# Kernel optimization log

Measured on AMD Instinct MI355X. Metric: run time of the kernel, lower is better.

Reference implementation:

```python
import math
import jax
import jax.numpy as jnp
from jax import lax
import numpy as np

D_MODEL = 1024
BATCH = 2
SEQ = 8192
DEPTH = 4

D_MIX = D_MODEL
W_GROUP = D_MIX // 4
D_FF = 2816
NORM_EPS = 1e-6
GROUP_NORM_EPS = 1e-5
CONV_W = 4

GLA_HEADS = 4
GLA_DK = W_GROUP // 2
GLA_DV = W_GROUP
GLA_HK = GLA_DK // GLA_HEADS
GLA_HV = GLA_DV // GLA_HEADS
GLA_RANK = 16
GLA_GATE_NORM = 16.0
GLA_CHUNK = 64
GLA_COLS = 2 * GLA_DK + 2 * GLA_DV + GLA_RANK

LRU_WIDTH = W_GROUP
LRU_BLOCKS = 4
LRU_BS = LRU_WIDTH // LRU_BLOCKS
LRU_C = 8.0
LRU_COLS = 2 * LRU_WIDTH

RW_WIDTH = W_GROUP
RW_HEADS = 4
RW_HS = RW_WIDTH // RW_HEADS
RW_W_RANK = 16
RW_A_RANK = 16
RW_V_RANK = 8
RW_G_RANK = 32
RW_DECAY_SCALE = math.exp(-0.5)
RW_GN_EPS = 64e-5
RW_COLS = 3 * RW_WIDTH + RW_W_RANK + RW_A_RANK + RW_G_RANK

SSD_DINNER = W_GROUP
SSD_HEADDIM = 64
SSD_HEADS = SSD_DINNER // SSD_HEADDIM
SSD_GROUPS = 2
SSD_DSTATE = 128
SSD_CHUNK = 128
SSD_CONV_DIM = SSD_DINNER + 2 * SSD_GROUPS * SSD_DSTATE
SSD_COLS = SSD_DINNER + SSD_CONV_DIM + SSD_HEADS

N_IN = GLA_COLS + LRU_COLS + RW_COLS + SSD_COLS


def split_cols(p, widths):
    offsets = [int(o) for o in np.cumsum(widths)[:-1]]
    return jnp.split(p, offsets, axis=-1)


def rmsnorm(x, w, eps=NORM_EPS):
    xf = x.astype(jnp.float32)
    y = xf * lax.rsqrt(jnp.mean(xf * xf, axis=-1, keepdims=True) + eps)
    return (y * w.astype(jnp.float32)).astype(x.dtype)


def swiglu(x, w_gate, w_up, w_down):
    return (jax.nn.silu(x @ w_gate) * (x @ w_up)) @ w_down


def causal_conv(x, w, b):
    k_w, ch = w.shape
    y = lax.conv_general_dilated(
        x, w[:, None, :].astype(x.dtype), window_strides=(1,), padding=[(k_w - 1, 0)],
        dimension_numbers=("NWC", "WIO", "NWC"), feature_group_count=ch)
    return y + b.astype(x.dtype)


def token_shift(x):
    return jnp.pad(x[:, :-1], ((0, 0), (1, 0), (0, 0)))


def gla_chunked(q, k, v, log_a):
    bsz, seq, heads, dk = q.shape
    dv = v.shape[-1]
    n_chunks = seq // GLA_CHUNK

    def chunks(t):
        return t.astype(jnp.float32).reshape(bsz, n_chunks, GLA_CHUNK, heads, t.shape[-1])

    q, k, v, log_a = chunks(q), chunks(k), chunks(v), chunks(log_a)
    b = jnp.cumsum(log_a, axis=2)
    b_last = b[:, :, -1:]
    q_dec = q * jnp.exp(b)
    k_dec = k * jnp.exp(-b)
    causal = jnp.tril(jnp.ones((GLA_CHUNK, GLA_CHUNK), dtype=bool))
    scores = jnp.where(causal, jnp.einsum("bnihd,bnjhd->bnhij", q_dec, k_dec), 0.0)
    o_intra = jnp.einsum("bnhij,bnjhv->bnihv", scores, v)
    kv_chunk = jnp.einsum("bnjhd,bnjhv->nbhdv", k * jnp.exp(b_last - b), v)
    decay_chunk = jnp.exp(jnp.moveaxis(b_last[:, :, 0], 1, 0))

    def step(state, inp):
        dec, kv = inp
        return dec[..., None] * state + kv, state

    _, s_prev = lax.scan(step, jnp.zeros((bsz, heads, dk, dv), jnp.float32), (decay_chunk, kv_chunk))
    o_inter = jnp.einsum("bnihd,nbhdv->bnihv", q_dec, s_prev)
    return (o_intra + o_inter).reshape(bsz, seq, heads, dv)


def gla_group(p, alpha_up, alpha_bias, norm_w):
    bsz, seq, _ = p.shape
    q, k, v, g, stem = split_cols(p, (GLA_DK, GLA_DK, GLA_DV, GLA_DV, GLA_RANK))
    log_a = jax.nn.log_sigmoid((stem @ alpha_up + alpha_bias).astype(jnp.float32)) / GLA_GATE_NORM
    heads_k = lambda t: t.reshape(bsz, seq, GLA_HEADS, GLA_HK)
    o = gla_chunked(heads_k(q) * (GLA_HK ** -0.5), heads_k(k),
                    v.reshape(bsz, seq, GLA_HEADS, GLA_HV), heads_k(log_a))
    o = rmsnorm(o, norm_w, GROUP_NORM_EPS).reshape(bsz, seq, GLA_DV).astype(p.dtype)
    return o * jax.nn.silu(g)


def _linear_recurrence_combine(left, right):
    a_l, b_l = left
    a_r, b_r = right
    return a_l * a_r, a_r * b_l + b_r


def rglru_group(p, conv_w, conv_b, w_a, b_a, w_x, b_x, lam):
    bsz, seq, _ = p.shape
    xb, gate = split_cols(p, (LRU_WIDTH, LRU_WIDTH))
    xb = causal_conv(xb, conv_w, conv_b)
    xblk = xb.reshape(bsz, seq, LRU_BLOCKS, LRU_BS)
    r = jax.nn.sigmoid(jnp.einsum("bsnk,nkj->bsnj", xblk, w_a).reshape(bsz, seq, LRU_WIDTH) + b_a)
    i = jax.nn.sigmoid(jnp.einsum("bsnk,nkj->bsnj", xblk, w_x).reshape(bsz, seq, LRU_WIDTH) + b_x)
    log_a = -LRU_C * r.astype(jnp.float32) * jax.nn.softplus(-lam.astype(jnp.float32))
    a = jnp.exp(log_a)
    u = jnp.sqrt(-jnp.expm1(2.0 * log_a)) * (i * xb).astype(jnp.float32)
    _, h = lax.associative_scan(_linear_recurrence_combine, (a, u), axis=1)
    return h.astype(p.dtype) * jax.nn.gelu(gate)


def rwkv7_scan(r, w, k, v, a, b):
    bsz, _, heads, n = r.shape
    xs = tuple(jnp.moveaxis(t, 1, 0) for t in (r, w, k, v, a, b))

    def step(state, inp):
        r_t, w_t, k_t, v_t, a_t, b_t = inp
        sa = jnp.einsum("bhvk,bhk->bhv", state, a_t)
        state = (state * w_t[:, :, None, :] + sa[..., None] * b_t[:, :, None, :]
                 + v_t[..., None] * k_t[:, :, None, :])
        return state, jnp.einsum("bhvk,bhk->bhv", state, r_t)

    _, y = lax.scan(step, jnp.zeros((bsz, heads, n, n), jnp.float32), xs)
    return jnp.moveaxis(y, 0, 1)


def rwkv7_group(p, mu, w0, w2, a0, a2, g2, k_k, k_a, r_k, gn_w, gn_b, v_first, v_mix):
    bsz, seq, _ = p.shape
    p = p + (token_shift(p) - p) * mu
    r, k, v, s_w, s_a, s_g = split_cols(p, (RW_WIDTH, RW_WIDTH, RW_WIDTH, RW_W_RANK, RW_A_RANK, RW_G_RANK))
    log_w = -RW_DECAY_SCALE * jax.nn.sigmoid((w0 + jnp.tanh(s_w) @ w2).astype(jnp.float32))
    a = jax.nn.sigmoid(a0 + s_a @ a2)
    g = jax.nn.sigmoid(s_g) @ g2
    if v_mix is not None:
        v0, v1, v2 = v_mix
        v = v + (v_first - v) * jax.nn.sigmoid(v0 + (v @ v1) @ v2)
    heads = lambda t: t.astype(jnp.float32).reshape(bsz, seq, RW_HEADS, RW_HS)
    kk = heads(k * k_k)
    kk = kk / jnp.maximum(jnp.sqrt(jnp.sum(kk * kk, axis=-1, keepdims=True)), 1e-12)
    k = k * (1.0 + (a - 1.0) * k_a)
    rh, kh, vh, ah = heads(r), heads(k), heads(v), heads(a)
    y = rwkv7_scan(rh, heads(jnp.exp(log_w)), kh, vh, -kk, kk * ah)
    mean = jnp.mean(y, axis=-1, keepdims=True)
    var = jnp.mean(jnp.square(y - mean), axis=-1, keepdims=True)
    y = ((y - mean) * lax.rsqrt(var + RW_GN_EPS)).reshape(bsz, seq, RW_WIDTH) * gn_w + gn_b
    bonus = jnp.sum(rh * kh * r_k.astype(jnp.float32), axis=-1, keepdims=True) * vh
    y = (y + bonus.reshape(bsz, seq, RW_WIDTH)).astype(p.dtype) * g
    return y, v


def ssd_chunked(x, d_a, b_in, c_in):
    bsz, seq, heads, hp = x.shape
    groups, n = b_in.shape[2], b_in.shape[3]
    rep = heads // groups
    nc = seq // SSD_CHUNK
    x = x.reshape(bsz, nc, SSD_CHUNK, groups, rep, hp)
    d_a = d_a.reshape(bsz, nc, SSD_CHUNK, groups, rep)
    b_in = b_in.astype(jnp.float32).reshape(bsz, nc, SSD_CHUNK, groups, n)
    c_in = c_in.astype(jnp.float32).reshape(bsz, nc, SSD_CHUNK, groups, n)
    cs = jnp.cumsum(d_a, axis=2)
    seg = cs[:, :, :, None] - cs[:, :, None, :]
    causal = jnp.tril(jnp.ones((SSD_CHUNK, SSD_CHUNK), dtype=bool))[:, :, None, None]
    decay = jnp.exp(jnp.where(causal, seg, -jnp.inf))
    cb = jnp.einsum("bclgn,bcsgn->bclsg", c_in, b_in)
    y_diag = jnp.einsum("bclsgr,bcsgrp->bclgrp", cb[..., None] * decay, x)
    cs_last = cs[:, :, -1]
    x_to_end = x * jnp.exp(cs_last[:, :, None] - cs)[..., None]
    states = jnp.einsum("bcsgn,bcsgrp->cbgrpn", b_in, x_to_end)

    def step(h, inp):
        dec, st = inp
        return dec[..., None, None] * h + st, h

    _, h_prev = lax.scan(step, jnp.zeros((bsz, groups, rep, hp, n), jnp.float32),
                         (jnp.moveaxis(jnp.exp(cs_last), 1, 0), states))
    y_off = jnp.einsum("bclgn,cbgrpn->bclgrp", c_in, h_prev) * jnp.exp(cs)[..., None]
    return (y_diag + y_off).reshape(bsz, seq, heads, hp)


def mamba2_group(p, conv_w, conv_b, dt_bias, a_log, d_skip, norm_w):
    bsz, seq, _ = p.shape
    z, xbc, dt = split_cols(p, (SSD_DINNER, SSD_CONV_DIM, SSD_HEADS))
    xbc = jax.nn.silu(causal_conv(xbc, conv_w, conv_b))
    xs, b_in, c_in = split_cols(xbc, (SSD_DINNER, SSD_GROUPS * SSD_DSTATE, SSD_GROUPS * SSD_DSTATE))
    dt = jax.nn.softplus(dt.astype(jnp.float32) + dt_bias.astype(jnp.float32))
    a = -jnp.exp(a_log.astype(jnp.float32))
    xh = xs.astype(jnp.float32).reshape(bsz, seq, SSD_HEADS, SSD_HEADDIM)
    grp = lambda t: t.reshape(bsz, seq, SSD_GROUPS, SSD_DSTATE)
    y = ssd_chunked(xh * dt[..., None], dt * a, grp(b_in), grp(c_in))
    y = y + d_skip.astype(jnp.float32)[:, None] * xh
    y = y.reshape(bsz, seq, SSD_DINNER) * jax.nn.silu(z.astype(jnp.float32))
    gsz = SSD_DINNER // SSD_GROUPS
    y = rmsnorm(y.reshape(bsz, seq, SSD_GROUPS, gsz), norm_w.reshape(SSD_GROUPS, gsz), GROUP_NORM_EPS)
    return y.reshape(bsz, seq, SSD_DINNER).astype(p.dtype)


def setup_inputs(seed: int = 0) -> dict:
    key = jax.random.key(seed)
    keys = jax.random.split(key, 64)
    counter = [0]

    def nk():
        k = keys[counter[0]]
        counter[0] += 1
        return k

    def nrm(shape, scale):
        return jax.random.normal(nk(), shape, jnp.float32) * scale

    def gain(shape):
        return 1.0 + nrm(shape, 0.02)

    def unif(shape, lo, hi):
        return jax.random.uniform(nk(), shape, jnp.float32, lo, hi)

    L = DEPTH
    lru_s = unif((L, LRU_WIDTH), 0.9, 0.999) ** (1.0 / LRU_C)
    dt0 = jnp.exp(unif((L, SSD_HEADS), math.log(1e-3), math.log(1e-1)))
# ... rest of the reference not shown
```

## Files before the change

kernel.hip:

```cpp
#include <hip/hip_runtime.h>
#include <hip/hip_cooperative_groups.h>
#include <cstdio>
#include <cstdint>
namespace cg = cooperative_groups;
namespace pg8 {
#define PG8_LAS __attribute__((address_space(3)))
typedef unsigned short bf16_t;
typedef short bf16x8 __attribute__((ext_vector_type(8)));
typedef float f32x4 __attribute__((ext_vector_type(4)));
typedef unsigned u32x4 __attribute__((ext_vector_type(4)));
constexpr int BM = 256, BK = 64, HALF = 128, HTB = HALF * BK * 2  , STAGE_BYTES = 8 * HTB, NXCD = 8, WGM = 8;

__host__ __device__ __forceinline__ int lds_byte(int r, int c) { const int st = (r >> 4) * 2 + (c >> 5), rr = r & 15, cc = c & 31, ob = rr * 64 + cc * 2; return st * 1024 + (ob ^ (((ob >> 9) & 1) << 5)); }
__host__ __device__ __forceinline__ void stage_rc(int b, int& R, int& C) { const int st = b / 1024, sb = b % 1024, swz = sb ^ (((sb >> 9) & 1) << 5); R = (st >> 1) * 16 + swz / 64; C = (st & 1) * 32 + (swz % 64) / 2; }
__host__ __device__ __forceinline__ int perm32(int rho) { const int n = rho >> 4, i = rho & 15; return 8 * (i >> 2) + 4 * n + (i & 3); }

struct Unit { int pm, pn; };
struct Gemm { const bf16_t* A; const bf16_t* Bt; int M, N, K; };

struct StaticOrder {
    int nM, nN, nwg, G, c;
    __host__ __device__ void init(int M, int N, int G_, int c_) { nM = M / BM; nN = N / BM; nwg = nM * nN; G = G_; c = c_; }
    __host__ __device__ bool next(int i, Unit& u) const {
        const long L = (long)i * G + c; if (L >= nwg) return false;
// ... 109 lines not shown
#pragma unroll
                    for (int n = 0; n < 2; ++n) acc[a][b][m][n] = (f32x4){0.f, 0.f, 0.f, 0.f};
        cur = nxt; cA = nA; cB = nB; ++ui;
        if constexpr (ALIGN_EPI) { if (wr == 1) PG8_BAR; }
    }
    PG8_WAIT_V(0);
    if constexpr (!ALIGN_EPI) { if (wr == 0) PG8_BAR; }
    PG8_BAR;
    if constexpr (Epi::AFTER_DRAIN) { E.fused(acc, cur, wr, wc, fr, fq, lds, wid, lane); S.done(cur); }
#undef PG8_SA
#undef PG8_SB
#undef PG8_STAGE
#undef PG8_LDA
#undef PG8_LDB
#undef PG8_MMA
#undef PG8_WAIT_V
#undef PG8_WAIT_L
#undef PG8_BAR
#undef PG8_SCHED
}
}
#define LAS __attribute__((address_space(3)))
typedef unsigned short bf16;
typedef float f4 __attribute__((ext_vector_type(4)));
typedef float f2 __attribute__((ext_vector_type(2)));
#define LO2(v) __builtin_shufflevector(v, v, 0, 1)
#define HI2(v) __builtin_shufflevector(v, v, 2, 3)
typedef unsigned u2 __attribute__((ext_vector_type(2)));
typedef unsigned u4 __attribute__((ext_vector_type(4)));
using pg8::f32x4;

constexpr int M = 16384, D = 1024, FF = 2816, NIN = 3156, NINP = 3328, NL = 4, SEQ = 8192;
constexpr int LDS_BYTES = 147456;
constexpr size_t HM = 524288;
constexpr size_t WS_WGU1 = 0, WS_WD1 = 22 * HM, WS_WIN = 33 * HM, WS_WOUT = 46 * HM, WS_WGU2 = 50 * HM, WS_WD2 = 72 * HM;
constexpr size_t MiB = 1048576;
constexpr size_t WS_XB = 42 * MiB;
constexpr size_t WS_OGLA = WS_XB, WS_YRW = WS_XB + 8 * MiB, WS_YSSD = WS_XB + 16 * MiB;
constexpr size_t WS_Y = 74 * MiB;
constexpr size_t WS_PROJ = 106 * MiB;
constexpr size_t WS_VFIRST = 210 * MiB;
constexpr size_t WS_SS = 226 * MiB;
constexpr size_t WS_RWR = 227 * MiB, WS_RWK = 235 * MiB, WS_RWV = 243 * MiB, WS_RWKK = 251 * MiB, WS_RWB = 259 * MiB;
constexpr size_t WS_RWW = 267 * MiB;
constexpr size_t WS_RWG = 283 * MiB;
constexpr size_t WS_RWBON = 291 * MiB;
constexpr size_t WS_XBC = 292 * MiB;
constexpr size_t WS_DT = 316 * MiB, WS_DEC = 317 * MiB;
constexpr size_t WS_LRA = 318 * MiB, WS_LRH = 334 * MiB;
constexpr size_t WS_SEGA = 350 * MiB, WS_SEGH = 351 * MiB, WS_CARRY = 352 * MiB;
constexpr int NCH = 32, CHL = SEQ / NCH;
constexpr size_t WS_RWP = 353 * MiB, WS_RWU = 357 * MiB;
constexpr size_t WS_GLU = 361 * MiB, WS_GLD = 363 * MiB;
constexpr size_t WS_SSU = 364 * MiB, WS_SSD = 372 * MiB;
constexpr size_t WS_CTL = 373 * MiB;
constexpr size_t WS_END = 374 * MiB;

constexpr int PC_GQ = 0, PC_GK = 128, PC_GV = 256, PC_GG = 512, PC_GSTEM = 768, PC_LX = 784, PC_LG = 1040, PC_RW = 1296, PC_SZ = 2128, PC_SXBC = 2384, PC_SDT = 3152;

__device__ __forceinline__ float bf2f(bf16 v) { return __uint_as_float((unsigned)v << 16); }
__device__ __forceinline__ float bflo(unsigned w) { return __uint_as_float(w << 16); }
__device__ __forceinline__ float bfhi(unsigned w) { return __uint_as_float(w & 0xffff0000u); }
__device__ __forceinline__ unsigned pk2(float lo, float hi) { return pg8::cvt_pk_bf16(lo, hi); }
__device__ __forceinline__ float sigmoidf_(float x) { return 1.f / (1.f + __expf(-x)); }
__device__ __forceinline__ float siluf_(float x) { return x / (1.f + __expf(-x)); }
__device__ __forceinline__ float tanhf_(float x) { return 1.f - 2.f / (1.f + __expf(2.f * x)); }
__device__ __forceinline__ float softplusf_(float x) { return fmaxf(x, 0.f) + log1pf(__expf(-fabsf(x))); }
__device__ __forceinline__ float gelu_tanh(float x) { const float u = 0.7978845608028654f * (x + 0.044715f * x * x * x); return 0.5f * x * (1.f + tanhf_(u)); }
__device__ __forceinline__ float wave_sum(float v) {
#pragma unroll
    for (int o = 1; o < 64; o <<= 1) v += __shfl_xor(v, o);
    return v;
}
__device__ __forceinline__ float dpp_mov(float x, const int ctrl_sel) {
    const int v = __builtin_bit_cast(int, x); int r;
    if (ctrl_sel == 0) r = __builtin_amdgcn_update_dpp(0, v, 0xB1, 0xF, 0xF, true);
    else if (ctrl_sel == 1) r = __builtin_amdgcn_update_dpp(0, v, 0x4E, 0xF, 0xF, true);
    else r = __builtin_amdgcn_update_dpp(0, v, 0x141, 0xF, 0xF, true);
    return __builtin_bit_cast(float, r);
}
__device__ __forceinline__ float red8(float x) { x += dpp_mov(x, 0); x += dpp_mov(x, 1); x += dpp_mov(x, 2); return x; }
__device__ __forceinline__ float rstd_row(const float* ss, int row) { const f4 p = *(const f4*)(ss + (size_t)row * 4); return rsqrtf(((p.x + p.y) + (p.z + p.w)) * (1.f / 1024.f) + 1e-6f); }

__device__ __forceinline__ void lds_barrier() { asm volatile("s_waitcnt lgkmcnt(0)" ::: "memory"); __builtin_amdgcn_s_barrier(); asm volatile("" ::: "memory"); }
struct EpiGU {
    static constexpr bool PERM = true, AFTER_DRAIN = true;
    bf16* H; const float* ss;
    __device__ __forceinline__ void fused(f32x4 (&acc)[2][2][4][2], const pg8::Unit& u, int wr, int wc, int fr, int fq, LAS unsigned char* lds, int wid, int lane) const {
#pragma unroll
        for (int ai = 0; ai < 2; ++ai)
#pragma unroll
            for (int m = 0; m < 4; ++m) {
                const int row = u.pm * 256 + ai * 128 + wr * 64 + m * 16 + fr; const float rs = rstd_row(ss, row);
                float hv[8];
#pragma unroll
                for (int n = 0; n < 2; ++n)
#pragma unroll
                    for (int e = 0; e < 4; ++e) { const float g = acc[ai][0][m][n][e] * rs, up = acc[ai][1][m][n][e] * rs; hv[n * 4 + e] = siluf_(g) * up; }
                u4 w; w.x = pk2(hv[0], hv[1]); w.y = pk2(hv[2], hv[3]); w.z = pk2(hv[4], hv[5]); w.w = pk2(hv[6], hv[7]);
                *(u4*)(H + (size_t)row * FF + u.pn * 128 + wc * 32 + 8 * fq) = w;
                asm volatile("" ::: "memory");
            }
    }
};
struct EpiProj {
    static constexpr bool PERM = true, AFTER_DRAIN = true;
    bf16* O; const float* ss;
    __device__ __forceinline__ void fused(f32x4 (&acc)[2][2][4][2], const pg8::Unit& u, int wr, int wc, int fr, int fq, LAS unsigned char* lds, int wid, int lane) const {
#pragma unroll
// ... 162 lines not shown
}
__device__ __forceinline__ void prep_lru(const float* const* in, unsigned char* ws, int l, int item, LAS unsigned char* lds, int tid) {
    const bf16* PROJ = (const bf16*)(ws + WS_PROJ); LAS float* X = (LAS float*)lds; LAS float* G = X + 32 * 256;
    const int t0 = item * 32; const float* cw = in[11] + l * 4 * 256; const float* cb = in[12] + l * 256;
#pragma unroll
    for (int it = 0; it < 2; ++it) { const int idx = tid + it * 512, t = idx >> 5, cv = idx & 31, tok = t0 + t, pos = tok & (SEQ - 1);
        f4 a0 = *(const f4*)(cb + cv * 8), a1 = *(const f4*)(cb + cv * 8 + 4);
#pragma unroll
        for (int k = 0; k < 4; ++k) { u4 x = (u4){0u, 0u, 0u, 0u}; if (pos - 3 + k >= 0) x = *(const u4*)(PROJ + (size_t)(tok - 3 + k) * NINP + PC_LX + cv * 8);
            const f4 w0 = *(const f4*)(cw + k * 256 + cv * 8), w1 = *(const f4*)(cw + k * 256 + cv * 8 + 4);
            a0 += w0 * (f4){bflo(x.x), bfhi(x.x), bflo(x.y), bfhi(x.y)}; a1 += w1 * (f4){bflo(x.z), bfhi(x.z), bflo(x.w), bfhi(x.w)}; }
        *(LAS f4*)(X + t * 256 + cv * 8) = a0; *(LAS f4*)(X + t * 256 + cv * 8 + 4) = a1; }
    __syncthreads();
    const int gsel = tid >> 8, c = tid & 255, blk = c >> 6, j = c & 63;
    { const float* pw = (gsel ? in[15] : in[13]) + (size_t)l * 16384 + blk * 4096 + j; const float bias = (gsel ? in[16] : in[14])[l * 256 + c];
#pragma unroll 1
      for (int kh = 0; kh < 2; ++kh) { float wv[32];
#pragma unroll
          for (int k = 0; k < 32; ++k) wv[k] = pw[(kh * 32 + k) * 64];
#pragma unroll 1
          for (int t = 0; t < 32; ++t) { const LAS f4* xr = (const LAS f4*)(X + t * 256 + blk * 64 + kh * 32); float d0 = 0.f, d1 = 0.f;
#pragma unroll
              for (int k4 = 0; k4 < 8; k4 += 2) { const f4 v = xr[k4], w = xr[k4 + 1];
                  d0 += v.x * wv[4 * k4] + v.y * wv[4 * k4 + 1] + v.z * wv[4 * k4 + 2] + v.w * wv[4 * k4 + 3];
                  d1 += w.x * wv[4 * k4 + 4] + w.y * wv[4 * k4 + 5] + w.z * wv[4 * k4 + 6] + w.w * wv[4 * k4 + 7]; }
              LAS float* gp = G + (gsel * 32 + t) * 256 + c;
              if (kh == 0) *gp = d0 + d1; else *gp = sigmoidf_(*gp + d0 + d1 + bias); } } }
    __syncthreads();
    { const float sp = softplusf_(-in[17][l * 256 + c]);
#pragma unroll 4
      for (int tt = 0; tt < 16; ++tt) { const int t = gsel * 16 + tt; const float r = G[t * 256 + c], ig = G[(32 + t) * 256 + c], la = -8.f * r * sp, av = __expf(la), u = sqrtf(fmaxf(1.f - av * av, 0.f)) * (ig * X[t * 256 + c]);
          G[t * 256 + c] = av; G[(32 + t) * 256 + c] = u; } }
    __syncthreads();
    if (tid < 256) { float h = 0.f, A = 1.f; float* LRA = (float*)(ws + WS_LRA); float* LRH = (float*)(ws + WS_LRH);
#pragma unroll 4
        for (int t = 0; t < 32; ++t) { const float av = G[t * 256 + c], u = G[(32 + t) * 256 + c];
            h = av * h + u; A *= av; const size_t o = (size_t)(t0 + t) * 256 + c; LRA[o] = A; LRH[o] = h; }
        ((float*)(ws + WS_SEGA))[item * 256 + c] = A; ((float*)(ws + WS_SEGH))[item * 256 + c] = h; }
    __syncthreads();
}
__device__ __forceinline__ void prep_ssd(const float* const* in, unsigned char* ws, int l, int item, int tid) {
    const bf16* PROJ = (const bf16*)(ws + WS_PROJ);
    const int t0 = item * 32; const float* cw = in[32] + l * 4 * 768; const float* cb = in[33] + l * 768;
#pragma unroll 2
    for (int it = 0; it < 6; ++it) { const int idx = tid + it * 512, t = idx / 96, cv = idx - t * 96, tok = t0 + t, pos = tok & (SEQ - 1);
        f4 a0 = *(const f4*)(cb + cv * 8), a1 = *(const f4*)(cb + cv * 8 + 4);
#pragma unroll
        for (int k = 0; k < 4; ++k) { u4 x = (u4){0u, 0u, 0u, 0u}; if (pos - 3 + k >= 0) x = *(const u4*)(PROJ + (size_t)(tok - 3 + k) * NINP + PC_SXBC + cv * 8);
            const f4 w0 = *(const f4*)(cw + k * 768 + cv * 8), w1 = *(const f4*)(cw + k * 768 + cv * 8 + 4);
            a0 += w0 * (f4){bflo(x.x), bfhi(x.x), bflo(x.y), bfhi(x.y)}; a1 += w1 * (f4){bflo(x.z), bfhi(x.z), bflo(x.w), bfhi(x.w)}; }
        u4 o; o.x = pk2(siluf_(a0.x), siluf_(a0.y)); o.y = pk2(siluf_(a0.z), siluf_(a0.w)); o.z = pk2(siluf_(a1.x), siluf_(a1.y)); o.w = pk2(siluf_(a1.z), siluf_(a1.w));
        *(u4*)((bf16*)(ws + WS_XBC) + (size_t)tok * 768 + cv * 8) = o; }
    if (tid < 128) { const int t = tid >> 2, hh = tid & 3, tok = t0 + t; const float dt = softplusf_(bf2f(PROJ[(size_t)tok * NINP + PC_SDT + hh]) + in[34][l * 4 + hh]);
        ((float*)(ws + WS_DT))[tok * 4 + hh] = dt; ((float*)(ws + WS_DEC))[tok * 4 + hh] = __expf(-dt * __expf(in[35][l * 4 + hh])); }
}
__device__ __forceinline__ void prep_rw(const float* const* in, unsigned char* ws, int l, int item, LAS unsigned char* lds, int tid) {
    const bf16* PROJ = (const bf16*)(ws + WS_PROJ); LAS float* P = (LAS float*)lds; LAS float* VV = (LAS float*)(lds + 32 * 832 * 4);
    const int t0 = item * 32; const float* mu = in[18] + l * 832;
    LAS float* V1 = VV + 256;
#pragma unroll
    for (int it = 0; it < 7; ++it) { const int idx = tid + it * 512; if (idx < 3328) { const int t = idx / 104, cv = idx - t * 104, tok = t0 + t;
        const bf16* pc = PROJ + (size_t)tok * NINP + PC_RW + cv * 8; const u4 cur = *(const u4*)pc; u4 prv = (u4){0u, 0u, 0u, 0u}; if (tok & (SEQ - 1)) prv = *(const u4*)(pc - NINP);
        const f4 m0 = *(const f4*)(mu + cv * 8), m1 = *(const f4*)(mu + cv * 8 + 4);
        const f4 c0 = (f4){bflo(cur.x), bfhi(cur.x), bflo(cur.y), bfhi(cur.y)}, c1 = (f4){bflo(cur.z), bfhi(cur.z), bflo(cur.w), bfhi(cur.w)};
        const f4 p0 = (f4){bflo(prv.x), bfhi(prv.x), bflo(prv.y), bfhi(prv.y)}, p1 = (f4){bflo(prv.z), bfhi(prv.z), bflo(prv.w), bfhi(prv.w)};
        f4 v0 = c0 + (p0 - c0) * m0, v1 = c1 + (p1 - c1) * m1;
        if (cv == 96 || cv == 97) { v0 = (f4){tanhf_(v0.x), tanhf_(v0.y), tanhf_(v0.z), tanhf_(v0.w)}; v1 = (f4){tanhf_(v1.x), tanhf_(v1.y), tanhf_(v1.z), tanhf_(v1.w)}; }
        else if (cv >= 100) { v0 = (f4){sigmoidf_(v0.x), sigmoidf_(v0.y), sigmoidf_(v0.z), sigmoidf_(v0.w)}; v1 = (f4){sigmoidf_(v1.x), sigmoidf_(v1.y), sigmoidf_(v1.z), sigmoidf_(v1.w)}; }
        *(LAS f4*)(P + t * 832 + cv * 8) = v0; *(LAS f4*)(P + t * 832 + cv * 8 + 4) = v1; } }
    if (l > 0) *(LAS f4*)(V1 + tid * 4) = *(const f4*)(in[25] + (size_t)(l - 1) * 2048 + tid * 4);
    __syncthreads();
    if (l > 0 && tid < 256) { const int t = tid >> 3, j = tid & 7; float s = 0.f;
#pragma unroll 4
        for (int c4 = 0; c4 < 64; ++c4) { const f4 pv = *(const LAS f4*)(P + t * 832 + 512 + 4 * c4); s += pv.x * V1[(4 * c4) * 8 + j] + pv.y * V1[(4 * c4 + 1) * 8 + j] + pv.z * V1[(4 * c4 + 2) * 8 + j] + pv.w * V1[(4 * c4 + 3) * 8 + j]; }
        VV[t * 8 + j] = s; }
    __syncthreads();
    const int half = tid >> 8, c = tid & 255, hh = c >> 6, lane = tid & 63;
    float zw[16], za[16], gg[16], zv[16];
    { const float w0 = in[19][l * 256 + c], a0 = in[21][l * 256 + c], v0 = l > 0 ? in[24][(l - 1) * 256 + c] : 0.f;
#pragma unroll
      for (int tt = 0; tt < 16; ++tt) { zw[tt] = w0; za[tt] = a0; gg[tt] = 0.f; zv[tt] = v0; } }
    const LAS float* ph = P + half * 16 * 832;
    { const float* w2p = in[20] + (size_t)l * 4096 + c; const float* a2p = in[22] + (size_t)l * 4096 + c;
#pragma unroll 1
      for (int j4 = 0; j4 < 4; ++j4) { const float wa = w2p[(4 * j4) * 256], wb = w2p[(4 * j4 + 1) * 256], wc_ = w2p[(4 * j4 + 2) * 256], wd_ = w2p[(4 * j4 + 3) * 256];
          const float aa = a2p[(4 * j4) * 256], ab = a2p[(4 * j4 + 1) * 256], ac = a2p[(4 * j4 + 2) * 256], ad = a2p[(4 * j4 + 3) * 256];
#pragma unroll
          for (int tt = 0; tt < 16; ++tt) { const f4 sw = *(const LAS f4*)(ph + tt * 832 + 768 + 4 * j4), sa = *(const LAS f4*)(ph + tt * 832 + 784 + 4 * j4);
              zw[tt] += sw.x * wa + sw.y * wb + sw.z * wc_ + sw.w * wd_; za[tt] += sa.x * aa + sa.y * ab + sa.z * ac + sa.w * ad; } } }
    { const float* g2p = in[23] + (size_t)l * 8192 + c;
#pragma unroll 1
      for (int j4 = 0; j4 < 8; ++j4) { const float ga = g2p[(4 * j4) * 256], gb = g2p[(4 * j4 + 1) * 256], gc = g2p[(4 * j4 + 2) * 256], gd = g2p[(4 * j4 + 3) * 256];
#pragma unroll
          for (int tt = 0; tt < 16; ++tt) { const f4 sg = *(const LAS f4*)(ph + tt * 832 + 800 + 4 * j4); gg[tt] += sg.x * ga + sg.y * gb + sg.z * gc + sg.w * gd; } } }
    if (l > 0) { const float* v2p = in[26] + (size_t)(l - 1) * 2048 + c;
#pragma unroll 1
      for (int j4 = 0; j4 < 2; ++j4) { const float va = v2p[(4 * j4) * 256], vb = v2p[(4 * j4 + 1) * 256], vc = v2p[(4 * j4 + 2) * 256], vd = v2p[(4 * j4 + 3) * 256];
#pragma unroll
          for (int tt = 0; tt < 16; ++tt) { const f4 sv = *(const LAS f4*)(VV + (half * 16 + tt) * 8 + 4 * j4); zv[tt] += sv.x * va + sv.y * vb + sv.z * vc + sv.w * vd; } } }
    const float kkw = in[27][l * 256 + c], kaw = in[28][l * 256 + c], rkw = in[29][l * 256 + c];
    float* VF = (float*)(ws + WS_VFIRST);
#pragma unroll
    for (int tt = 0; tt < 16; ++tt) { const int t = half * 16 + tt; const size_t o = (size_t)(t0 + t) * 256 + c; const LAS float* pr = P + t * 832;
        const float r = pr[c], k = pr[256 + c]; float v = pr[512 + c];
        const float wd = __expf(-0.6065306597126334f * sigmoidf_(zw[tt])), av = sigmoidf_(za[tt]), g = gg[tt];
        if (l > 0) v = v + (VF[o] - v) * sigmoidf_(zv[tt]); else VF[o] = v;
        float kk = k * kkw; const float nrm = sqrtf(wave_sum(kk * kk)); kk = kk / fmaxf(nrm, 1e-12f);
// ... 129 lines not shown
        lds_barrier();
        if (MODE == 1) { const f4 y = *(const LAS f4*)(LO + st * 64 + 4 * si); u2 w; w.x = pk2(y.x, y.y); w.y = pk2(y.z, y.w); *(u2*)(gO + (size_t)(tokb + sub * 32 + st) * 256 + hh * 64 + 4 * si) = w; }
    }
    if (MODE == 0) { *(f4*)gU = (f4){s[0], s[1], s[2], s[3]}; if (vcol == 0) *(f4*)((float*)(ws + WS_GLD) + item * 32 + 4 * sl) = (f4){dp[0], dp[1], dp[2], dp[3]}; }
    __syncthreads();
}
template <int MODE> __device__ __forceinline__ void scan_ssd(unsigned char* ws, int item, LAS unsigned char* lds, int tid) {
    LAS float* LB = (LAS float*)lds; LAS float* LC = LB + 4096; LAS float* LX = LB + 8192; LAS float* LD = LB + 10240; LAS float* LY = LB + 10304;
    const bf16* XBC = (const bf16*)(ws + WS_XBC); const float* DT = (const float*)(ws + WS_DT); const float* DEC = (const float*)(ws + WS_DEC); bf16* gY = (bf16*)(ws + WS_YSSD);
    const int bh = item / NCH, ch = item % NCH, hh = bh & 3, tokb = (bh >> 2) * SEQ + ch * CHL, nsub = CHL / 32;
    const int st = tid >> 4, si = tid & 15, p = tid >> 3, sl = tid & 7, g = hh >> 1;
    float* gU = (float*)(ws + WS_SSU) + (size_t)item * 8192 + p * 128 + 16 * sl;
    f2 s[8]; float dprod = 1.f;
#pragma unroll
    for (int i = 0; i < 4; ++i) { f4 a = (f4){0.f, 0.f, 0.f, 0.f}; if (MODE == 1) a = *(const f4*)(gU + 4 * i); s[2 * i] = LO2(a); s[2 * i + 1] = HI2(a); }
    u4 pb, pc = (u4){0u, 0u, 0u, 0u}; u2 px; float pdt, pdec;
    { const size_t tok = tokb + st; const bf16* q = XBC + tok * 768; pb = *(const u4*)(q + 256 + g * 128 + 8 * si); if (MODE == 1) pc = *(const u4*)(q + 512 + g * 128 + 8 * si); px = *(const u2*)(q + hh * 64 + 4 * si); pdt = DT[tok * 4 + hh]; pdec = DEC[tok * 4 + hh]; }
    for (int sub = 0; sub < nsub; ++sub) {
        { const int o = st * 128 + 8 * si;
          *(LAS f4*)(LB + o) = (f4){bflo(pb.x), bfhi(pb.x), bflo(pb.y), bfhi(pb.y)}; *(LAS f4*)(LB + o + 4) = (f4){bflo(pb.z), bfhi(pb.z), bflo(pb.w), bfhi(pb.w)};
          if (MODE == 1) { *(LAS f4*)(LC + o) = (f4){bflo(pc.x), bfhi(pc.x), bflo(pc.y), bfhi(pc.y)}; *(LAS f4*)(LC + o + 4) = (f4){bflo(pc.z), bfhi(pc.z), bflo(pc.w), bfhi(pc.w)}; }
          *(LAS f4*)(LX + st * 64 + 4 * si) = (f4){bflo(px.x) * pdt, bfhi(px.x) * pdt, bflo(px.y) * pdt, bfhi(px.y) * pdt};
          if (si == 0) LD[st] = pdec; }
        lds_barrier();
        if (sub + 1 < nsub) { const size_t tok = tokb + (sub + 1) * 32 + st; const bf16* q = XBC + tok * 768; pb = *(const u4*)(q + 256 + g * 128 + 8 * si); if (MODE == 1) pc = *(const u4*)(q + 512 + g * 128 + 8 * si); px = *(const u2*)(q + hh * 64 + 4 * si); pdt = DT[tok * 4 + hh]; pdec = DEC[tok * 4 + hh]; }
        {   f4 bb[4], cc[4]; float xv, dc;
#pragma unroll
            for (int q4 = 0; q4 < 4; ++q4) cc[q4] = (f4){0.f, 0.f, 0.f, 0.f};
#define SS_LOAD(T) { const int o_ = ((T) & 31) * 128 + 16 * sl; _Pragma("unroll") for (int q4 = 0; q4 < 4; ++q4) { bb[q4] = *(const LAS f4*)(LB + o_ + 4 * q4); if (MODE == 1) cc[q4] = *(const LAS f4*)(LC + o_ + 4 * q4); } xv = LX[((T) & 31) * 64 + p]; dc = LD[(T) & 31]; }
            SS_LOAD(0)
#pragma unroll 2
            for (int t = 0; t < 32; ++t) { f4 cb_[4], cc_[4]; const float cx = xv, cd = dc;
#pragma unroll
                for (int q4 = 0; q4 < 4; ++q4) { cb_[q4] = bb[q4]; cc_[q4] = cc[q4]; }
                SS_LOAD(t + 1)
                if (MODE == 0) dprod *= cd;
                const f2 cd2 = (f2){cd, cd}, cx2 = (f2){cx, cx}; f2 y2 = (f2){0.f, 0.f};
#pragma unroll
                for (int q4 = 0; q4 < 4; ++q4) {
                    s[2 * q4] = s[2 * q4] * cd2 + LO2(cb_[q4]) * cx2; s[2 * q4 + 1] = s[2 * q4 + 1] * cd2 + HI2(cb_[q4]) * cx2;
                    if (MODE == 1) { y2 = s[2 * q4] * LO2(cc_[q4]) + y2; y2 = s[2 * q4 + 1] * HI2(cc_[q4]) + y2; } }
                if (MODE == 1) LY[t * 64 + p] = red8(y2.x + y2.y); }
#undef SS_LOAD
        }
        lds_barrier();
        if (MODE == 1) { const f4 y = *(const LAS f4*)(LY + st * 64 + 4 * si); u2 w; w.x = pk2(y.x, y.y); w.y = pk2(y.z, y.w); *(u2*)(gY + (size_t)(tokb + sub * 32 + st) * 256 + hh * 64 + 4 * si) = w; }
    }
    if (MODE == 0) {
#pragma unroll
        for (int i = 0; i < 4; ++i) *(f4*)(gU + 4 * i) = (f4){s[2 * i].x, s[2 * i].y, s[2 * i + 1].x, s[2 * i + 1].y};
        if (tid == 0) ((float*)(ws + WS_SSD))[item] = dprod; }
    __syncthreads();
}
__device__ __forceinline__ void scan_lru_carry(unsigned char* ws, int tid) {
    const float* SA = (const float*)(ws + WS_SEGA); const float* SH = (const float*)(ws + WS_SEGH); float* CY = (float*)(ws + WS_CARRY);
    const int b = tid >> 8, c = tid & 255; float h = 0.f;
#pragma unroll 8
    for (int sg = 0; sg < 256; ++sg) { const int o = (b * 256 + sg) * 256 + c; CY[o] = h; h = SA[o] * h + SH[o]; }
}
__device__ __forceinline__ void combine_gla(unsigned char* ws, int bh, int tid) {
    float* gU = (float*)(ws + WS_GLU) + (size_t)bh * NCH * 2048 + tid * 4; const float* gD = (const float*)(ws + WS_GLD) + bh * NCH * 32 + (tid & 7) * 4; f4 s = (f4){0.f, 0.f, 0.f, 0.f};
#pragma unroll 4
    for (int c = 0; c < NCH; ++c) { const f4 u = *(const f4*)(gU + (size_t)c * 2048), d = *(const f4*)(gD + c * 32); *(f4*)(gU + (size_t)c * 2048) = s; s = s * d + u; }
}
__device__ __forceinline__ void combine_ssd(unsigned char* ws, int q, int tid) {
    const int bh = q >> 2; float* gU = (float*)(ws + WS_SSU) + (size_t)bh * NCH * 8192 + (q & 3) * 2048 + tid * 4; const float* gD = (const float*)(ws + WS_SSD) + bh * NCH; f4 s = (f4){0.f, 0.f, 0.f, 0.f};
#pragma unroll 4
    for (int c = 0; c < NCH; ++c) { const f4 u = *(const f4*)(gU + (size_t)c * 8192); const float d = gD[c]; *(f4*)(gU + (size_t)c * 8192) = s; s = s * d + u; }
}
template <int MODE> __device__ __forceinline__ void phase_scan(const float* const* in, unsigned char* ws, int l, LAS unsigned char* lds, int tid) {
    constexpr int NI = 8 * NCH;
    for (int it = blockIdx.x; it < 3 * NI + (MODE == 0 ? 1 : 0); it += gridDim.x) {
        if (it < NI) scan_rw<MODE>(ws, it, lds, tid);
        else if (it < 2 * NI) scan_ssd<MODE>(ws, it - NI, lds, tid);
        else if (it < 3 * NI) scan_gla<MODE>(in, ws, l, it - 2 * NI, lds, tid);
        else scan_lru_carry(ws, tid);
    }
}
__device__ __forceinline__ void phase_combine(const float* const* in, unsigned char* ws, int l, LAS unsigned char* lds, int tid) {
    const int wave = __builtin_amdgcn_readfirstlane(tid >> 6), lane = tid & 63; constexpr int NCW = 104;
    if ((int)gridDim.x > NCW + 8) {
        if ((int)blockIdx.x < 64) combine_rw(ws, blockIdx.x * 8 + wave, lane);
        else if ((int)blockIdx.x < 72) combine_gla(ws, blockIdx.x - 64, tid);
        else if ((int)blockIdx.x < NCW) combine_ssd(ws, blockIdx.x - 72, tid);
        else phase_convert(in, ws, l, 3, lds, ((int)blockIdx.x - NCW) * 8 + wave, ((int)gridDim.x - NCW) * 8, wave, lane);
    } else {
        for (int it = blockIdx.x; it < NCW; it += gridDim.x) {
            if (it < 64) combine_rw(ws, it * 8 + wave, lane);
            else if (it < 72) combine_gla(ws, it - 64, tid);
            else combine_ssd(ws, it - 72, tid);
        }
        phase_convert(in, ws, l, 3, lds, blockIdx.x * 8 + wave, gridDim.x * 8, wave, lane);
    }
}
__device__ __forceinline__ float red16(float x) { x += __shfl_xor(x, 1); x += __shfl_xor(x, 2); x += __shfl_xor(x, 4); x += __shfl_xor(x, 8); return x; }
__device__ __forceinline__ void phase_post(const float* const* in, unsigned char* ws, int l, int gw, int NGW, int lane) {
    const bf16* PROJ = (const bf16*)(ws + WS_PROJ); bf16* Y = (bf16*)(ws + WS_Y); const int c = 4 * lane, hh = lane >> 4;
    const f4 gnorm = *(const f4*)(in[10] + l * 64 + (c & 63)), gnw = *(const f4*)(in[30] + l * 256 + c), gnb = *(const f4*)(in[31] + l * 256 + c), snw = *(const f4*)(in[37] + l * 256 + c);
    const float dsk = in[36][l * 4 + hh];
    for (int tok = gw; tok < M; tok += NGW) { const bf16* pp = PROJ + (size_t)tok * NINP; const size_t o = (size_t)tok * 256 + c; bf16* yo = Y + (size_t)tok * D + c;
        { const u2 ov = *(const u2*)((const bf16*)(ws + WS_OGLA) + o), gv = *(const u2*)(pp + PC_GG + c);
          const float o0 = bflo(ov.x), o1 = bfhi(ov.x), o2 = bflo(ov.y), o3 = bfhi(ov.y);
          const float rs = rsqrtf(red16((o0 * o0 + o1 * o1) + (o2 * o2 + o3 * o3)) * (1.f / 64.f) + 1e-5f);
          u2 w; w.x = pk2(o0 * rs * gnorm.x * siluf_(bflo(gv.x)), o1 * rs * gnorm.y * siluf_(bfhi(gv.x))); w.y = pk2(o2 * rs * gnorm.z * siluf_(bflo(gv.y)), o3 * rs * gnorm.w * siluf_(bfhi(gv.y))); *(u2*)(yo) = w; }
        { const f4 A = *(const f4*)((const float*)(ws + WS_LRA) + o), H = *(const f4*)((const float*)(ws + WS_LRH) + o), cy = *(const f4*)((const float*)(ws + WS_CARRY) + (size_t)(tok >> 5) * 256 + c);
          const u2 gv = *(const u2*)(pp + PC_LG + c);
          u2 w; w.x = pk2((H.x + A.x * cy.x) * gelu_tanh(bflo(gv.x)), (H.y + A.y * cy.y) * gelu_tanh(bfhi(gv.x))); w.y = pk2((H.z + A.z * cy.z) * gelu_tanh(bflo(gv.y)), (H.w + A.w * cy.w) * gelu_tanh(bfhi(gv.y))); *(u2*)(yo + 256) = w; }
        { const u2 yv = *(const u2*)((const bf16*)(ws + WS_YRW) + o), vv = *(const u2*)((const bf16*)(ws + WS_RWV) + o), gv = *(const u2*)((const bf16*)(ws + WS_RWG) + o);
          const float bon = ((const float*)(ws + WS_RWBON))[tok * 4 + hh];
          float y0 = bflo(yv.x), y1 = bfhi(yv.x), y2 = bflo(yv.y), y3 = bfhi(yv.y);
          const float mean = red16((y0 + y1) + (y2 + y3)) * (1.f / 64.f); y0 -= mean; y1 -= mean; y2 -= mean; y3 -= mean;
          const float rs = rsqrtf(red16((y0 * y0 + y1 * y1) + (y2 * y2 + y3 * y3)) * (1.f / 64.f) + 64e-5f);
          u2 w; w.x = pk2((y0 * rs * gnw.x + gnb.x + bon * bflo(vv.x)) * bflo(gv.x), (y1 * rs * gnw.y + gnb.y + bon * bfhi(vv.x)) * bfhi(gv.x));
          w.y = pk2((y2 * rs * gnw.z + gnb.z + bon * bflo(vv.y)) * bflo(gv.y), (y3 * rs * gnw.w + gnb.w + bon * bfhi(vv.y)) * bfhi(gv.y)); *(u2*)(yo + 512) = w; }
        { const u2 yv = *(const u2*)((const bf16*)(ws + WS_YSSD) + o), xv = *(const u2*)((const bf16*)(ws + WS_XBC) + (size_t)tok * 768 + c), zv = *(const u2*)(pp + PC_SZ + c);
          const float y0 = (bflo(yv.x) + dsk * bflo(xv.x)) * siluf_(bflo(zv.x)), y1 = (bfhi(yv.x) + dsk * bfhi(xv.x)) * siluf_(bfhi(zv.x)), y2 = (bflo(yv.y) + dsk * bflo(xv.y)) * siluf_(bflo(zv.y)), y3 = (bfhi(yv.y) + dsk * bfhi(xv.y)) * siluf_(bfhi(zv.y));
          float q = red16((y0 * y0 + y1 * y1) + (y2 * y2 + y3 * y3)); q += __shfl_xor(q, 16);
          const float rs = rsqrtf(q * (1.f / 128.f) + 1e-5f);
          u2 w; w.x = pk2(y0 * rs * snw.x, y1 * rs * snw.y); w.y = pk2(y2 * rs * snw.z, y3 * rs * snw.w); *(u2*)(yo + 768) = w; }
    }
}
#ifndef PROBE_GEMM
#define PROBE_GEMM 1
#endif
#ifndef PROBE_SCAN
#define PROBE_SCAN 1
#endif
// ... 93 lines not shown
```

Measured before the change: 6.049 ms.

## Replace sequential Mamba-2 SSD scan with chunked MFMA state-space dual form

Replaces the per-token recurrent SSD scan with the chunked SSD formulation. Pass A computes per-chunk states as (decay-scaled X)^T B via bf16 MFMA over 128-token chunks with a wave-level cumsum of log-decays. Pass B computes the intra-chunk causal C·B^T mask plus the inter-chunk C·S contribution, again with MFMA. Stored decay becomes log-space and the chunk count rises to 64 with a larger state buffer. This trades serial scalar recurrence for matrix-core work, at the cost of extra bf16 rounding of intermediate states and more workspace traffic.

```diff
diff --git a/kernel.hip b/kernel.hip
--- a/kernel.hip
+++ b/kernel.hip
@@ -185,9 +185,10 @@
 constexpr int NCH = 32, CHL = SEQ / NCH;
 constexpr size_t WS_RWP = 353 * MiB, WS_RWU = 357 * MiB;
 constexpr size_t WS_GLU = 361 * MiB, WS_GLD = 363 * MiB;
-constexpr size_t WS_SSU = 364 * MiB, WS_SSD = 372 * MiB;
-constexpr size_t WS_CTL = 373 * MiB;
-constexpr size_t WS_END = 374 * MiB;
+constexpr int NCS = 64;
+constexpr size_t WS_SSU = 364 * MiB, WS_SSD = 380 * MiB;
+constexpr size_t WS_CTL = 381 * MiB;
+constexpr size_t WS_END = 382 * MiB;
 
 constexpr int PC_GQ = 0, PC_GK = 128, PC_GV = 256, PC_GG = 512, PC_GSTEM = 768, PC_LX = 784, PC_LG = 1040, PC_RW = 1296, PC_SZ = 2128, PC_SXBC = 2384, PC_SDT = 3152;
 
@@ -456,7 +457,7 @@
         u4 o; o.x = pk2(siluf_(a0.x), siluf_(a0.y)); o.y = pk2(siluf_(a0.z), siluf_(a0.w)); o.z = pk2(siluf_(a1.x), siluf_(a1.y)); o.w = pk2(siluf_(a1.z), siluf_(a1.w));
         *(u4*)((bf16*)(ws + WS_XBC) + (size_t)tok * 768 + cv * 8) = o; }
     if (tid < 128) { const int t = tid >> 2, hh = tid & 3, tok = t0 + t; const float dt = softplusf_(bf2f(PROJ[(size_t)tok * NINP + PC_SDT + hh]) + in[34][l * 4 + hh]);
-        ((float*)(ws + WS_DT))[tok * 4 + hh] = dt; ((float*)(ws + WS_DEC))[tok * 4 + hh] = __expf(-dt * __expf(in[35][l * 4 + hh])); }
+        ((float*)(ws + WS_DT))[tok * 4 + hh] = dt; ((float*)(ws + WS_DEC))[tok * 4 + hh] = -dt * __expf(in[35][l * 4 + hh]); }
 }
 __device__ __forceinline__ void prep_rw(const float* const* in, unsigned char* ws, int l, int item, LAS unsigned char* lds, int tid) {
     const bf16* PROJ = (const bf16*)(ws + WS_PROJ); LAS float* P = (LAS float*)lds; LAS float* VV = (LAS float*)(lds + 32 * 832 * 4);
@@ -692,6 +693,102 @@
         if (tid == 0) ((float*)(ws + WS_SSD))[item] = dprod; }
     __syncthreads();
 }
+typedef short s8v __attribute__((ext_vector_type(8)));
+#define MFMA16(a, b, c) __builtin_amdgcn_mfma_f32_16x16x32_bf16(a, b, c, 0, 0, 0)
+constexpr int SP = 136;
+__device__ __forceinline__ bf16 u4_elem(const u4& w, int e) { const unsigned x = (e >> 1) == 0 ? w.x : (e >> 1) == 1 ? w.y : (e >> 1) == 2 ? w.z : w.w; return (bf16)((e & 1) ? (x >> 16) : (x & 0xffffu)); }
+__device__ __forceinline__ void ssd_cumsum(unsigned char* ws, int tok0, int g, LAS float* CS, int tid) {
+    const int wave = tid >> 6, lane = tid & 63;
+    if (wave < 2) { const float* DA = (const float*)(ws + WS_DEC); const float a0 = DA[(size_t)(tok0 + 2 * lane) * 4 + 2 * g + wave], a1 = DA[(size_t)(tok0 + 2 * lane + 1) * 4 + 2 * g + wave]; float v = a0 + a1;
+#pragma unroll
+        for (int o = 1; o < 64; o <<= 1) { const float t = __shfl_up(v, o); if (lane >= o) v += t; }
+        CS[wave * 128 + 2 * lane] = v - a1; CS[wave * 128 + 2 * lane + 1] = v; }
+}
+__device__ __forceinline__ void ssd_passA(unsigned char* ws, int item, LAS unsigned char* lds, int tid) {
+    const int b = item >> 7, g = (item >> 6) & 1, ch = item & 63, tok0 = b * SEQ + ch * 128;
+    LAS bf16* LB = (LAS bf16*)(lds + 34816); LAS bf16* LX = (LAS bf16*)(lds + 69632); LAS float* CS = (LAS float*)(lds + 139264);
+    const bf16* XBC = (const bf16*)(ws + WS_XBC); const float* DT = (const float*)(ws + WS_DT);
+    ssd_cumsum(ws, tok0, g, CS, tid);
+    const int sr = tid >> 2, part = tid & 3;
+    { const bf16* q = XBC + (size_t)(tok0 + sr) * 768 + 256 + g * 128 + part * 32;
+#pragma unroll
+      for (int v = 0; v < 4; ++v) { const u4 w = *(const u4*)(q + 8 * v);
+#pragma unroll
+          for (int e = 0; e < 8; ++e) LB[(part * 32 + 8 * v + e) * SP + sr] = u4_elem(w, e); } }
+    lds_barrier();
+    { const int hl = part >> 1, p0 = (part & 1) * 32, h = 2 * g + hl; const float sc = DT[(size_t)(tok0 + sr) * 4 + h] * __expf(CS[hl * 128 + 127] - CS[hl * 128 + sr]);
+      const bf16* q = XBC + (size_t)(tok0 + sr) * 768 + h * 64 + p0;
+#pragma unroll
+      for (int v = 0; v < 4; ++v) { const u4 w = *(const u4*)(q + 8 * v);
+#pragma unroll
+          for (int e = 0; e < 8; ++e) LX[(hl * 64 + p0 + 8 * v + e) * SP + sr] = (bf16)pk2(bf2f(u4_elem(w, e)) * sc, 0.f); } }
+    lds_barrier();
+    const int wave = tid >> 6, lane = tid & 63, r16 = lane & 15, q4 = lane >> 4, hl = wave >> 2, pt = wave & 3;
+    f32x4 acc[8];
+#pragma unroll
+    for (int nt = 0; nt < 8; ++nt) acc[nt] = (f32x4){0.f, 0.f, 0.f, 0.f};
+#pragma unroll
+    for (int ks = 0; ks < 4; ++ks) { const s8v af = *(const LAS s8v*)(LX + (hl * 64 + 16 * pt + r16) * SP + 32 * ks + 8 * q4);
+#pragma unroll
+        for (int nt = 0; nt < 8; ++nt) { const s8v bfr = *(const LAS s8v*)(LB + (16 * nt + r16) * SP + 32 * ks + 8 * q4); acc[nt] = MFMA16(af, bfr, acc[nt]); } }
+    float* gU = (float*)(ws + WS_SSU) + ((size_t)(b * 4 + 2 * g + hl) * NCS + ch) * 8192;
+#pragma unroll
+    for (int nt = 0; nt < 8; ++nt)
+#pragma unroll
+        for (int i = 0; i < 4; ++i) gU[(16 * pt + 4 * q4 + i) * 128 + 16 * nt + r16] = acc[nt][i];
+    if (tid < 2) ((float*)(ws + WS_SSD))[(b * 4 + 2 * g + tid) * NCS + ch] = __expf(CS[tid * 128 + 127]);
+    __syncthreads();
+}
+__device__ __forceinline__ void ssd_passB(unsigned char* ws, int item, LAS unsigned char* lds, int tid) {
+    const int b = item >> 7, g = (item >> 6) & 1, ch = item & 63, tok0 = b * SEQ + ch * 128;
+    LAS bf16* LC = (LAS bf16*)lds; LAS bf16* LB = (LAS bf16*)(lds + 34816); LAS bf16* LX = (LAS bf16*)(lds + 69632); LAS bf16* LS = (LAS bf16*)(lds + 104448); LAS float* CS = (LAS float*)(lds + 139264);
+    const bf16* XBC = (const bf16*)(ws + WS_XBC); const float* DT = (const float*)(ws + WS_DT); bf16* gY = (bf16*)(ws + WS_YSSD);
+    ssd_cumsum(ws, tok0, g, CS, tid);
+    const int sr = tid >> 2, part = tid & 3;
+    { const bf16* q = XBC + (size_t)(tok0 + sr) * 768;
+#pragma unroll
+      for (int v = 0; v < 4; ++v) { *(LAS u4*)(LB + sr * SP + part * 32 + 8 * v) = *(const u4*)(q + 256 + g * 128 + part * 32 + 8 * v); *(LAS u4*)(LC + sr * SP + part * 32 + 8 * v) = *(const u4*)(q + 512 + g * 128 + part * 32 + 8 * v); } }
+    { const int hl = part >> 1, p0 = (part & 1) * 32, h = 2 * g + hl; const float sc = DT[(size_t)(tok0 + sr) * 4 + h];
+      const bf16* q = XBC + (size_t)(tok0 + sr) * 768 + h * 64 + p0;
+#pragma unroll
+      for (int v = 0; v < 4; ++v) { const u4 w = *(const u4*)(q + 8 * v);
+#pragma unroll
+          for (int e = 0; e < 8; ++e) LX[(hl * 64 + p0 + 8 * v + e) * SP + sr] = (bf16)pk2(bf2f(u4_elem(w, e)) * sc, 0.f); } }
+    { const int hl = sr >> 6, p = sr & 63; const float* gS = (const float*)(ws + WS_SSU) + ((size_t)(b * 4 + 2 * g + hl) * NCS + ch) * 8192 + p * 128 + part * 32;
+#pragma unroll
+      for (int v = 0; v < 4; ++v) { const f4 x0 = *(const f4*)(gS + 8 * v), x1 = *(const f4*)(gS + 8 * v + 4); u4 w; w.x = pk2(x0.x, x0.y); w.y = pk2(x0.z, x0.w); w.z = pk2(x1.x, x1.y); w.w = pk2(x1.z, x1.w); *(LAS u4*)(LS + sr * SP + part * 32 + 8 * v) = w; } }
+    lds_barrier();
+    const int wave = tid >> 6, lane = tid & 63, r16 = lane & 15, q4 = lane >> 4, lt = wave;
+    f32x4 cb[8];
+#pragma unroll
+    for (int st = 0; st < 8; ++st) cb[st] = (f32x4){0.f, 0.f, 0.f, 0.f};
+#pragma unroll
+    for (int ks = 0; ks < 4; ++ks) { const s8v af = *(const LAS s8v*)(LC + (16 * lt + r16) * SP + 32 * ks + 8 * q4);
+#pragma unroll
+        for (int st = 0; st < 8; ++st) { const s8v bfr = *(const LAS s8v*)(LB + (16 * st + r16) * SP + 32 * ks + 8 * q4); cb[st] = MFMA16(af, bfr, cb[st]); } }
+#pragma unroll 1
+    for (int hl = 0; hl < 2; ++hl) {
+        lds_barrier();
+#pragma unroll
+        for (int st = 0; st < 8; ++st)
+#pragma unroll
+            for (int i = 0; i < 4; ++i) { const int l = 16 * lt + 4 * q4 + i, s2 = 16 * st + r16; const float m = (s2 <= l) ? cb[st][i] * __expf(CS[hl * 128 + l] - CS[hl * 128 + s2]) : 0.f; LB[l * SP + s2] = (bf16)pk2(m, 0.f); }
+        lds_barrier();
+        f32x4 yd[4], yo[4];
+#pragma unroll
+        for (int p4 = 0; p4 < 4; ++p4) { yd[p4] = (f32x4){0.f, 0.f, 0.f, 0.f}; yo[p4] = (f32x4){0.f, 0.f, 0.f, 0.f}; }
+#pragma unroll
+        for (int ks = 0; ks < 4; ++ks) { const s8v mf = *(const LAS s8v*)(LB + (16 * lt + r16) * SP + 32 * ks + 8 * q4), cf = *(const LAS s8v*)(LC + (16 * lt + r16) * SP + 32 * ks + 8 * q4);
+#pragma unroll
+            for (int p4 = 0; p4 < 4; ++p4) { const s8v xf = *(const LAS s8v*)(LX + (hl * 64 + 16 * p4 + r16) * SP + 32 * ks + 8 * q4), sf = *(const LAS s8v*)(LS + (hl * 64 + 16 * p4 + r16) * SP + 32 * ks + 8 * q4);
+                yd[p4] = MFMA16(xf, mf, yd[p4]); yo[p4] = MFMA16(sf, cf, yo[p4]); } }
+        const float el = __expf(CS[hl * 128 + 16 * lt + r16]);
+#pragma unroll
+        for (int p4 = 0; p4 < 4; ++p4) { const f32x4 y = yd[p4] + yo[p4] * el; u2 w; w.x = pk2(y[0], y[1]); w.y = pk2(y[2], y[3]);
+            *(u2*)(gY + (size_t)(tok0 + 16 * lt + r16) * 256 + (2 * g + hl) * 64 + 16 * p4 + 4 * q4) = w; }
+    }
+    __syncthreads();
+}
 __device__ __forceinline__ void scan_lru_carry(unsigned char* ws, int tid) {
     const float* SA = (const float*)(ws + WS_SEGA); const float* SH = (const float*)(ws + WS_SEGH); float* CY = (float*)(ws + WS_CARRY);
     const int b = tid >> 8, c = tid & 255; float h = 0.f;
@@ -704,15 +801,15 @@
     for (int c = 0; c < NCH; ++c) { const f4 u = *(const f4*)(gU + (size_t)c * 2048), d = *(const f4*)(gD + c * 32); *(f4*)(gU + (size_t)c * 2048) = s; s = s * d + u; }
 }
 __device__ __forceinline__ void combine_ssd(unsigned char* ws, int q, int tid) {
-    const int bh = q >> 2; float* gU = (float*)(ws + WS_SSU) + (size_t)bh * NCH * 8192 + (q & 3) * 2048 + tid * 4; const float* gD = (const float*)(ws + WS_SSD) + bh * NCH; f4 s = (f4){0.f, 0.f, 0.f, 0.f};
+    const int bh = q >> 2; float* gU = (float*)(ws + WS_SSU) + (size_t)bh * NCS * 8192 + (q & 3) * 2048 + tid * 4; const float* gD = (const float*)(ws + WS_SSD) + bh * NCS; f4 s = (f4){0.f, 0.f, 0.f, 0.f};
 #pragma unroll 4
-    for (int c = 0; c < NCH; ++c) { const f4 u = *(const f4*)(gU + (size_t)c * 8192); const float d = gD[c]; *(f4*)(gU + (size_t)c * 8192) = s; s = s * d + u; }
+    for (int c = 0; c < NCS; ++c) { const f4 u = *(const f4*)(gU + (size_t)c * 8192); const float d = gD[c]; *(f4*)(gU + (size_t)c * 8192) = s; s = s * d + u; }
 }
 template <int MODE> __device__ __forceinline__ void phase_scan(const float* const* in, unsigned char* ws, int l, LAS unsigned char* lds, int tid) {
     constexpr int NI = 8 * NCH;
     for (int it = blockIdx.x; it < 3 * NI + (MODE == 0 ? 1 : 0); it += gridDim.x) {
         if (it < NI) scan_rw<MODE>(ws, it, lds, tid);
-        else if (it < 2 * NI) scan_ssd<MODE>(ws, it - NI, lds, tid);
+        else if (it < 2 * NI) { if (MODE == 0) ssd_passA(ws, it - NI, lds, tid); else ssd_passB(ws, it - NI, lds, tid); }
         else if (it < 3 * NI) scan_gla<MODE>(in, ws, l, it - 2 * NI, lds, tid);
         else scan_lru_carry(ws, tid);
     }
```

After: 5.662 ms. 6.4% less time.
